# Kernel optimization log

Measured on AMD Instinct MI355X. Metric: run time of the kernel, lower is better.

Reference implementation:

```python
import functools
import jax, jax.numpy as jnp
from jax import lax
import numpy as np

D_MODEL = 4096
BATCH = 4
SEQ = 2048
DEPTH = 2
DEC_BATCH = 32
DEC_SEQ = 1
PAST_LEN = 16384

EPS = 1e-6
SWA_HD = 64
SWA_HQ = (D_MODEL // 2) // SWA_HD
SWA_KV = SWA_HQ // 8
SWA_G = SWA_HQ // SWA_KV
SWA_W = SWA_HQ * SWA_HD
SWA_KVW = SWA_KV * SWA_HD
WINDOW = 128
ROPE_THETA = 10000.0
GLA_H = 4
GLA_W = D_MODEL // 4
GLA_DV = GLA_W // GLA_H
GLA_DK = GLA_DV // 2
GLA_KW = GLA_H * GLA_DK
GLA_RANK = 16
GLA_TAU = 16.0
GLA_CHUNK = 64
MEM_LEN = 256
MEM_H = 4
MEM_W = D_MODEL // 4
MEM_HD = MEM_W // MEM_H
IN_SIZES = (SWA_W, SWA_KVW, SWA_KVW, SWA_W, GLA_KW, GLA_KW, GLA_W, GLA_RANK, GLA_W, MEM_W, MEM_W)
N_IN = int(sum(IN_SIZES))
SPLIT_IDX = [int(i) for i in np.cumsum(IN_SIZES)[:-1]]


def rmsnorm(x, g):
    xf = x.astype(jnp.float32)
    y = xf * lax.rsqrt(jnp.mean(xf * xf, axis=-1, keepdims=True) + EPS)
    return (y * g.astype(jnp.float32)).astype(x.dtype)


def rope(x, pos):
    half = x.shape[-1] // 2
    inv = ROPE_THETA ** (-jnp.arange(half, dtype=jnp.float32) / half)
    ang = pos.astype(jnp.float32)[:, None] * inv[None, :]
    cos, sin = jnp.cos(ang)[:, None, :], jnp.sin(ang)[:, None, :]
    xf = x.astype(jnp.float32)
    x1, x2 = xf[..., :half], xf[..., half:]
    return jnp.concatenate([x1 * cos - x2 * sin, x2 * cos + x1 * sin], axis=-1).astype(x.dtype)


def sink_softmax(s, mask, sinks):
    sk = sinks.astype(jnp.float32).reshape(SWA_KV, SWA_G, 1, 1)
    s = jnp.where(mask, s, -jnp.inf)
    m = jnp.maximum(jnp.max(s, axis=-1, keepdims=True), sk)
    p = jnp.exp(s - m)
    return p / (jnp.sum(p, axis=-1, keepdims=True) + jnp.exp(sk - m))


def swa_prompt(q, k, v, sinks):
    B, T = q.shape[:2]
    nb = T // WINDOW
    qb = q.reshape(B, nb, WINDOW, SWA_KV, SWA_G, SWA_HD)

    def band(t):
        tb = t.reshape(B, nb, WINDOW, SWA_KV, SWA_HD)
        prev = jnp.concatenate([jnp.zeros_like(tb[:, :1]), tb[:, :-1]], axis=1)
        return jnp.concatenate([prev, tb], axis=2)

    kw, vw = band(k), band(v)
    s = jnp.einsum('bnqkgd,bnskd->bnkgqs', qb, kw).astype(jnp.float32) * (SWA_HD ** -0.5)
    qi = jnp.arange(WINDOW)[:, None]
    sj = jnp.arange(2 * WINDOW)[None, :]
    diff = qi + WINDOW - sj
    blk = jnp.arange(nb)[:, None, None]
    mask = (diff >= 0) & (diff < WINDOW) & ((blk > 0) | (sj >= WINDOW))
    p = sink_softmax(s, mask[:, None, None], sinks)
    o = jnp.einsum('bnkgqs,bnskd->bnqkgd', p.astype(vw.dtype), vw).reshape(B, T, SWA_W)
    return o, k[:, T - WINDOW:], v[:, T - WINDOW:]


def swa_sample(q, k, v, sinks, kbuf, vbuf):
    B, T = q.shape[:2]
    WB = kbuf.shape[1]
    kall = jnp.concatenate([kbuf, k.astype(kbuf.dtype)], axis=1)
    vall = jnp.concatenate([vbuf, v.astype(vbuf.dtype)], axis=1)
    qpos = PAST_LEN + jnp.arange(T)
    kpos = PAST_LEN - WB + jnp.arange(WB + T)
    d = qpos[:, None] - kpos[None, :]
    mask = (d >= 0) & (d < WINDOW)
    qg = q.reshape(B, T, SWA_KV, SWA_G, SWA_HD)
    s = jnp.einsum('btkgd,bskd->bkgts', qg, kall.astype(q.dtype)).astype(jnp.float32) * (SWA_HD ** -0.5)
    p = sink_softmax(s, mask, sinks)
    o = jnp.einsum('bkgts,bskd->btkgd', p.astype(q.dtype), vall.astype(q.dtype)).reshape(B, T, SWA_W)
    return o, kall[:, -WB:], vall[:, -WB:]


def gla(q, k, v, g, s0):
    B, T = q.shape[:2]
    C = GLA_CHUNK if T >= GLA_CHUNK else T
    pad = (-T) % C
    n = (T + pad) // C

    def prep(t):
        t = jnp.pad(t.astype(jnp.float32), ((0, 0), (0, pad), (0, 0), (0, 0)))
        return jnp.moveaxis(t.reshape(B, n, C, *t.shape[2:]), 1, 0)

    qs, ks, vs, gs = prep(q * (GLA_DK ** -0.5)), prep(k), prep(v), prep(g)
    tri = jnp.tril(jnp.ones((C, C), dtype=bool))[None, :, :, None, None]

    def step(S, inp):
        qc, kc, vc, gc = inp
        b = jnp.cumsum(gc, axis=1)
        o_inter = jnp.einsum('bihk,bhkv->bihv', qc * jnp.exp(b), S)
        decay = jnp.exp(jnp.where(tri, b[:, :, None] - b[:, None, :], -jnp.inf))
        a = jnp.einsum('bihk,bjhk,bijhk->bijh', qc, kc, decay)
        o_intra = jnp.einsum('bijh,bjhv->bihv', a, vc)
        bl = b[:, -1]
        S = S * jnp.exp(bl)[..., None] + jnp.einsum('bjhk,bjhv->bhkv', kc * jnp.exp(bl[:, None] - b), vc)
        return S, o_inter + o_intra

    S, o = lax.scan(step, s0.astype(jnp.float32), (qs, ks, vs, gs))
    o = jnp.moveaxis(o, 0, 1).reshape(B, n * C, GLA_H, GLA_DV)[:, :T]
    return o, S.astype(s0.dtype)


def mem_kv(mem, g, w):
    B, M, _ = mem.shape
    h = rmsnorm(mem, g) @ w
    mk, mv = jnp.split(h, 2, axis=-1)
    return mk.reshape(B, M, MEM_H, MEM_HD), mv.reshape(B, M, MEM_H, MEM_HD)


def mem_attn(q, mk, mv):
    B, T = q.shape[:2]
    s = jnp.einsum('bthd,bmhd->bhtm', q, mk.astype(q.dtype)).astype(jnp.float32) * (MEM_HD ** -0.5)
    p = jax.nn.softmax(s, axis=-1)
    return jnp.einsum('bhtm,bmhd->bthd', p.astype(q.dtype), mv.astype(q.dtype)).reshape(B, T, MEM_W)


def mixer_layer(x, pos, mk, mv, swa_fn, gla_s0, norm_g, w_in, sinks, gla_w_gate, gla_b_gate, gla_norm_g, w_out):
    B, T, _ = x.shape
    h = rmsnorm(x, norm_g) @ w_in
    sq, sk, sv, sgate, gq, gk, gv, glr, ggate, mq, mgate = jnp.split(h, SPLIT_IDX, axis=-1)
    sq = rope(sq.reshape(B, T, SWA_HQ, SWA_HD), pos)
    sk = rope(sk.reshape(B, T, SWA_KV, SWA_HD), pos)
    sv = sv.reshape(B, T, SWA_KV, SWA_HD)
    o_swa, kbuf, vbuf = swa_fn(sq, sk, sv, sinks)
    glog = jax.nn.log_sigmoid((glr @ gla_w_gate + gla_b_gate).astype(jnp.float32)) / GLA_TAU
    o_gla, S = gla(gq.reshape(B, T, GLA_H, GLA_DK), gk.reshape(B, T, GLA_H, GLA_DK),
                   gv.reshape(B, T, GLA_H, GLA_DV), glog.reshape(B, T, GLA_H, GLA_DK), gla_s0)
    o_gla = rmsnorm(o_gla.astype(x.dtype), gla_norm_g.reshape(GLA_H, GLA_DV)).reshape(B, T, GLA_W)
    o_mem = mem_attn(mq.reshape(B, T, MEM_H, MEM_HD), mk, mv)
    y = jnp.concatenate([o_swa * jax.nn.silu(sgate), o_gla * jax.nn.silu(ggate),
                         o_mem * jax.nn.silu(mgate)], axis=-1) @ w_out
    return x + y, kbuf, vbuf, S


def setup_inputs(seed: int = 0) -> dict:
    key = jax.random.key(seed)
    ks = jax.random.split(key, 20)
    f32 = jnp.float32
    nrm = lambda k, shape, sc: jax.random.normal(k, shape, f32) * sc
    wb = min(WINDOW, PAST_LEN)
    return {
        "x_prompt": nrm(ks[0], (BATCH, SEQ, D_MODEL), 1.0),
        "mem_prompt": nrm(ks[1], (BATCH, MEM_LEN, D_MODEL), 1.0),
        "x_sample": nrm(ks[2], (DEC_BATCH, DEC_SEQ, D_MODEL), 1.0),
        "cache_swa_k": nrm(ks[3], (DEPTH, DEC_BATCH, wb, SWA_KV, SWA_HD), 1.0),
        "cache_swa_v": nrm(ks[4], (DEPTH, DEC_BATCH, wb, SWA_KV, SWA_HD), 1.0),
        "state_gla": nrm(ks[5], (DEPTH, DEC_BATCH, GLA_H, GLA_DK, GLA_DV), 0.3),
        "cache_mem_k": nrm(ks[6], (DEPTH, DEC_BATCH, MEM_LEN, MEM_H, MEM_HD), 1.0),
        "cache_mem_v": nrm(ks[7], (DEPTH, DEC_BATCH, MEM_LEN, MEM_H, MEM_HD), 1.0),
        "norm_g": 1.0 + nrm(ks[8], (DEPTH, D_MODEL), 0.02),
        "w_in": nrm(ks[9], (DEPTH, D_MODEL, N_IN), D_MODEL ** -0.5),
        "attn_sinks": nrm(ks[10], (DEPTH, SWA_HQ), 0.5),
        "gla_w_gate": nrm(ks[11], (DEPTH, GLA_RANK, GLA_KW), GLA_RANK ** -0.5),
        "gla_b_gate": nrm(ks[12], (DEPTH, GLA_KW), 0.1),
        "gla_norm_g": 1.0 + nrm(ks[13], (DEPTH, GLA_W), 0.02),
        "mem_norm_g": 1.0 + nrm(ks[14], (DEPTH, D_MODEL), 0.02),
        "w_mem_kv": nrm(ks[15], (DEPTH, D_MODEL, 2 * MEM_W), D_MODEL ** -0.5),
        "w_out": nrm(ks[16], (DEPTH, D_MODEL, D_MODEL), D_MODEL ** -0.5),
        "final_norm_g": 1.0 + nrm(ks[17], (D_MODEL,), 0.02),
    }


def reference(x_prompt, mem_prompt, x_sample, cache_swa_k, cache_swa_v, state_gla, cache_mem_k, cache_mem_v,
              norm_g, w_in, attn_sinks, gla_w_gate, gla_b_gate, gla_norm_g, mem_norm_g, w_mem_kv, w_out,
              final_norm_g):
    B, T = x_prompt.shape[:2]
    Bd, Td = x_sample.shape[:2]
    pos_p = jnp.arange(T)
    pos_s = PAST_LEN + jnp.arange(Td)
    xp, xs = x_prompt, x_sample
    kp_l, vp_l, sp_l, mkp_l, mvp_l, ks_l, vs_l, ss_l = [], [], [], [], [], [], [], []
    for l in range(DEPTH):
        lw = (norm_g[l], w_in[l], attn_sinks[l], gla_w_gate[l], gla_b_gate[l], gla_norm_g[l], w_out[l])
        mk_p, mv_p = mem_kv(mem_prompt, mem_norm_g[l], w_mem_kv[l])
        s0_p = jnp.zeros((B, GLA_H, GLA_DK, GLA_DV), xp.dtype)
        xp, kb, vb, Sp = mixer_layer(xp, pos_p, mk_p, mv_p, swa_prompt, s0_p, *lw)
        swa_s = functools.partial(swa_sample, kbuf=cache_swa_k[l], vbuf=cache_swa_v[l])
        xs, kbs, vbs, Ss = mixer_layer(xs, pos_s, cache_mem_k[l], cache_mem_v[l], swa_s, state_gla[l], *lw)
        kp_l.append(kb); vp_l.append(vb); sp_l.append(Sp); mkp_l.append(mk_p); mvp_l.append(mv_p)
        ks_l.append(kbs); vs_l.append(vbs); ss_l.append(Ss)
    y_prompt = rmsnorm(xp, final_norm_g)
    y_sample = rmsnorm(xs, final_norm_g)
    return (y_prompt, y_sample, jnp.stack(kp_l), jnp.stack(vp_l), jnp.stack(sp_l), jnp.stack(mkp_l),
            jnp.stack(mvp_l), jnp.stack(ks_l), jnp.stack(vs_l), jnp.stack(ss_l))
```

## Files before the change

### kernel.hip

```cpp
#include <hip/hip_runtime.h>
#include <hip/hip_cooperative_groups.h>
#include <cstdio>
#include <cstdint>
namespace cg = cooperative_groups;
#define MK_ONE_LAUNCH 1
namespace pg8 {
#define PG8_LAS __attribute__((address_space(3)))
typedef unsigned short bf16_t;
typedef short bf16x8 __attribute__((ext_vector_type(8)));
typedef float f32x4 __attribute__((ext_vector_type(4)));
typedef unsigned u32x4 __attribute__((ext_vector_type(4)));
constexpr int BM = 256, BK = 64, HALF = 128, HTB = HALF * BK * 2  , STAGE_BYTES = 8 * HTB, NXCD = 8, WGM = 8;

__host__ __device__ __forceinline__ int lds_byte(int r, int c) { const int st = (r >> 4) * 2 + (c >> 5), rr = r & 15, cc = c & 31, ob = rr * 64 + cc * 2; return st * 1024 + (ob ^ (((ob >> 9) & 1) << 5)); }
__host__ __device__ __forceinline__ void stage_rc(int b, int& R, int& C) { const int st = b / 1024, sb = b % 1024, swz = sb ^ (((sb >> 9) & 1) << 5); R = (st >> 1) * 16 + swz / 64; C = (st & 1) * 32 + (swz % 64) / 2; }
__host__ __device__ __forceinline__ int perm32(int rho) { const int n = rho >> 4, i = rho & 15; return 8 * (i >> 2) + 4 * n + (i & 3); }

struct Unit { int pm, pn; };
struct Gemm { const bf16_t* A; const bf16_t* Bt; int M, N, K; };

struct StaticOrder {
    int nM, nN, nwg, G, c;
    __host__ __device__ void init(int M, int N, int G_, int c_) { nM = M / BM; nN = N / BM; nwg = nM * nN; G = G_; c = c_; }
    __host__ __device__ bool next(int i, Unit& u) const {
// ... 610 lines not shown
        if (tok >= 0) {
            const bf16_t* src = H + (size_t)(b * SEQ + tok) * NP + kvh * 64 + half * 32;
#pragma unroll
            for (int i = 0; i < 4; ++i) { kv[i] = *(const u32x4*)(src + C_SK + i * 8); vv[i] = *(const u32x4*)(src + C_SV + i * 8); }
        }
#pragma unroll
        for (int i = 0; i < 4; ++i) *(u32x4*)(Ks + r * 72 + half * 32 + i * 8) = kv[i];
#pragma unroll
        for (int i = 0; i < 4; ++i)
#pragma unroll
            for (int e = 0; e < 4; ++e) {
                const unsigned wv = vv[i][e];
                Vt[(half * 32 + i * 8 + 2 * e) * 280 + r] = (bf16_t)(wv & 0xffffu);
                Vt[(half * 32 + i * 8 + 2 * e + 1) * 280 + r] = (bf16_t)(wv >> 16);
            }
        for (int i = tid; i < 576; i += 512) ((unsigned*)(Ks + 256 * 72))[i] = 0u;
        { const int d = tid >> 3, cc = 256 + (tid & 7) * 2; *(unsigned*)(Vt + d * 280 + cc) = 0u; }
    }
    __syncthreads();
    for (int g = 0; g < 8; ++g) {
        const int head = kvh * 8 + g;
        bf16x8 qf[2]; qf[0] = qc0; qf[1] = qc1;
        { const int hn = kvh * 8 + (g < 7 ? g + 1 : g);
          qc0 = *(const bf16x8*)(H + qrow * NP + C_SQ + hn * 64 + quad * 8); qc1 = *(const bf16x8*)(H + qrow * NP + C_SQ + hn * 64 + 32 + quad * 8); }
        u32x2 gwv[4];
#pragma unroll
        for (int mt = 0; mt < 4; ++mt) gwv[mt] = *(const u32x2*)(H + qrow * NP + C_SG + head * 64 + mt * 16 + quad * 4);
        f32x4 s[10];
#pragma unroll
        for (int i = 0; i < 10; ++i) {
            s[i] = (f32x4){0.f, 0.f, 0.f, 0.f};
            const bf16_t* kp = Ks + ((w + i) * 16 + c16) * 72 + quad * 8;
#pragma unroll
            for (int ks = 0; ks < 2; ++ks) s[i] = mfma16(*(const bf16x8*)(kp + ks * 32), qf[ks], s[i]);
        }
        const float sink = sinks[head];
        float mx = sink;
        int qiv = qi + 128 - (w * 16 + quad * 4); asm volatile("" : "+v"(qiv));
        const int lowlim = blk > 0 ? 0 : 128;
#pragma unroll
        for (int i = 0; i < 10; ++i)
#pragma unroll
            for (int j = 0; j < 4; ++j) {
                const int sj = (w + i) * 16 + quad * 4 + j, diff = qiv - (i * 16 + j);
                const bool valid = (unsigned)diff < 128u && sj >= lowlim;
                s[i][j] = valid ? s[i][j] : -INFINITY;
                mx = fmaxf(mx, s[i][j]);
            }
        mx = fmaxf(mx, __shfl_xor(mx, 16)); mx = fmaxf(mx, __shfl_xor(mx, 32));
        float sum = 0.f;
#pragma unroll
        for (int i = 0; i < 10; ++i)
#pragma unroll
            for (int j = 0; j < 4; ++j) { const float p = __expf(s[i][j] - mx); s[i][j] = p; sum += p; }
        sum += __shfl_xor(sum, 16); sum += __shfl_xor(sum, 32);
        sum += __expf(sink - mx);
        const float inv = __builtin_amdgcn_rcpf(sum);
        f32x4 o[4];
#pragma unroll
        for (int mt = 0; mt < 4; ++mt) o[mt] = (f32x4){0.f, 0.f, 0.f, 0.f};
#pragma unroll
        for (int st = 0; st < 5; ++st) {
            const bf16x8 pb = pack8(s[2 * st], s[2 * st + 1]);
#pragma unroll
            for (int mt = 0; mt < 4; ++mt) {
                const bf16_t* vp = Vt + (mt * 16 + c16) * 280 + (w + 2 * st) * 16 + quad * 4;
                o[mt] = mfma16(cat4(*(const s16x4*)vp, *(const s16x4*)(vp + 16)), pb, o[mt]);
            }
        }
#pragma unroll
        for (int mt = 0; mt < 4; ++mt) {
            const int d = mt * 16 + quad * 4;
            const u32x2 gw = gwv[mt];
            u32x2 ow;
            ow.x = pk2(o[mt][0] * inv * silu(bflo(gw.x)), o[mt][1] * inv * silu(bfhi(gw.x)));
            ow.y = pk2(o[mt][2] * inv * silu(bflo(gw.y)), o[mt][3] * inv * silu(bfhi(gw.y)));
            *(u32x2*)(Gt + qrow * DM + head * 64 + d) = ow;
        }
    }
}

DI void mem_unit(unsigned char* lds, const bf16_t* H, const bf16_t* MKV, bf16_t* Gt, int u, int tid) {
    const int qt = u & 15, h = (u >> 4) & 3, b = u >> 6;
    const int lane = tid & 63, w = tid >> 6, c16 = lane & 15, quad = lane >> 4;
    const size_t qrow = (size_t)(b * SEQ + qt * 128 + w * 16 + c16);
    const int srow = tid >> 3, seg = tid & 7;
    const bf16_t* ksrc = MKV + (size_t)(b * 256 + srow) * 2048 + h * 256 + seg * 32;
    const bf16_t* vsrc = MKV + (size_t)(b * 256 + lane) * 2048 + 1024 + h * 256 + w * 32;
#define MEM_KBUF(i) ((bf16_t*)(lds + (i) * 33792))
#define MEM_VBUF(i) ((bf16_t*)(lds + 67584 + (i) * 36864))
#define MEM_WRITE_K(buf) do { _Pragma("unroll") for (int i_ = 0; i_ < 4; ++i_) *(u32x4*)(MEM_KBUF(buf) + srow * 264 + seg * 32 + i_ * 8) = pre[i_]; } while (0)
#define MEM_WRITE_V(buf) do { _Pragma("unroll") for (int i_ = 0; i_ < 4; ++i_) _Pragma("unroll") for (int e_ = 0; e_ < 4; ++e_) { \
        MEM_VBUF(buf)[(w * 32 + i_ * 8 + 2 * e_) * 72 + lane] = (bf16_t)(pre[i_][e_] & 0xffffu); MEM_VBUF(buf)[(w * 32 + i_ * 8 + 2 * e_ + 1) * 72 + lane] = (bf16_t)(pre[i_][e_] >> 16); } } while (0)
#define MEM_LOAD_K(c) do { _Pragma("unroll") for (int i_ = 0; i_ < 4; ++i_) pre[i_] = *(const u32x4*)(ksrc + (size_t)(c) * 64 * 2048 + i_ * 8); } while (0)
#define MEM_LOAD_V(c) do { _Pragma("unroll") for (int i_ = 0; i_ < 4; ++i_) pre[i_] = *(const u32x4*)(vsrc + (size_t)(c) * 64 * 2048 + i_ * 8); } while (0)
    u32x4 pre[4];
    MEM_LOAD_K(0);
    bf16x8 qf[8];
#pragma unroll
    for (int ks = 0; ks < 8; ++ks) qf[ks] = *(const bf16x8*)(H + qrow * NP + C_MQ + h * 256 + ks * 32 + quad * 8);
    __syncthreads();
    MEM_WRITE_K(0); MEM_LOAD_K(1);
    f32x4 s[16];
#pragma unroll
    for (int c = 0; c < 4; ++c) {
        __syncthreads();
        if (c == 0) { MEM_WRITE_K(1); MEM_LOAD_K(2); }
        else if (c == 1) { MEM_WRITE_K(0); MEM_LOAD_K(3); }
        else if (c == 2) { MEM_WRITE_K(1); MEM_LOAD_V(0); }
        else { MEM_WRITE_V(0); MEM_LOAD_V(1); }
#pragma unroll
        for (int kt = 0; kt < 4; ++kt) {
            f32x4 a = {0.f, 0.f, 0.f, 0.f};
            const bf16_t* kp = MEM_KBUF(c & 1) + (kt * 16 + c16) * 264 + quad * 8;
#pragma unroll
            for (int ks = 0; ks < 8; ++ks) a = mfma16(*(const bf16x8*)(kp + ks * 32), qf[ks], a);
            s[c * 4 + kt] = a;
        }
    }
    u32x2 gwv[16];
#pragma unroll
    for (int mt = 0; mt < 16; ++mt) gwv[mt] = *(const u32x2*)(H + qrow * NP + C_MG + h * 256 + mt * 16 + quad * 4);
    float mx = -INFINITY;
#pragma unroll
    for (int i = 0; i < 16; ++i)
#pragma unroll
        for (int j = 0; j < 4; ++j) mx = fmaxf(mx, s[i][j]);
    mx = fmaxf(mx, __shfl_xor(mx, 16)); mx = fmaxf(mx, __shfl_xor(mx, 32));
    float sum = 0.f;
#pragma unroll
    for (int i = 0; i < 16; ++i)
#pragma unroll
        for (int j = 0; j < 4; ++j) { const float p = __expf(s[i][j] - mx); s[i][j] = p; sum += p; }
    sum += __shfl_xor(sum, 16); sum += __shfl_xor(sum, 32);
    const float inv = __builtin_amdgcn_rcpf(sum);
    bf16x8 pbv[8];
#pragma unroll
    for (int i = 0; i < 8; ++i) pbv[i] = pack8(s[2 * i], s[2 * i + 1]);
    f32x4 o[16];
#pragma unroll
    for (int mt = 0; mt < 16; ++mt) o[mt] = (f32x4){0.f, 0.f, 0.f, 0.f};
#pragma unroll
    for (int c = 0; c < 4; ++c) {
        __syncthreads();
        if (c == 0) { MEM_WRITE_V(1); MEM_LOAD_V(2); }
        else if (c == 1) { MEM_WRITE_V(0); MEM_LOAD_V(3); }
        else if (c == 2) { MEM_WRITE_V(1); }
#pragma unroll
        for (int st = 0; st < 2; ++st) {
            const bf16x8 pb = pbv[c * 2 + st];
#pragma unroll
            for (int mt = 0; mt < 16; ++mt) {
                const bf16_t* vp = MEM_VBUF(c & 1) + (mt * 16 + c16) * 72 + (2 * st) * 16 + quad * 4;
                o[mt] = mfma16(cat4(*(const s16x4*)vp, *(const s16x4*)(vp + 16)), pb, o[mt]);
            }
        }
    }
#pragma unroll
    for (int mt = 0; mt < 16; ++mt) {
        const int d = mt * 16 + quad * 4;
        const u32x2 gw = gwv[mt];
        u32x2 ow;
        ow.x = pk2(o[mt][0] * inv * silu(bflo(gw.x)), o[mt][1] * inv * silu(bfhi(gw.x)));
        ow.y = pk2(o[mt][2] * inv * silu(bflo(gw.y)), o[mt][3] * inv * silu(bfhi(gw.y)));
        *(u32x2*)(Gt + qrow * DM + 3072 + h * 256 + d) = ow;
    }
#undef MEM_KBUF
#undef MEM_VBUF
#undef MEM_WRITE_K
#undef MEM_WRITE_V
#undef MEM_LOAD_K
#undef MEM_LOAD_V
}

DI float logsig16(float z) { return (fminf(z, 0.f) - __logf(1.f + __expf(-fabsf(z)))) * 0.0625f; }

constexpr int GI_QS = 0, GI_AS = 17408, GI_VT = 26624, GI_BYTES = 63488;
DI void gla_prep_unit(unsigned char* lds, const bf16_t* H, const float* wg, const float* bg, f32x4* Ug, float* EBLg, unsigned char* IMG, int u, int tid) {
    const int ch = u & 31, h = (u >> 5) & 3, b = u >> 7;
    bf16_t* Qs = (bf16_t*)(lds + GI_QS);
    bf16_t* As = (bf16_t*)(lds + GI_AS);
    bf16_t* Vt = (bf16_t*)(lds + GI_VT);
    bf16_t* Ks = (bf16_t*)(lds + 63488);
    bf16_t* Kt = (bf16_t*)(lds + 80896);
    float* LR = (float*)(lds + 99328);
    float* WgL = (float*)(lds + 103424);
    float* GT = (float*)(lds + 111616);
    const int lane = tid & 63, w = tid >> 6, c16 = lane & 15, quad = lane >> 4;
    const size_t row0 = (size_t)(b * SEQ + ch * 64);
    __syncthreads();
    { const int i = tid >> 3, r2 = (tid & 7) * 2; const unsigned wv = *(const unsigned*)(H + (row0 + i) * NP + C_LR + r2); LR[i * 16 + r2] = bflo(wv); LR[i * 16 + r2 + 1] = bfhi(wv); }
#pragma unroll
    for (int r = 0; r < 4; ++r) { const int idx = tid + 512 * r; WgL[idx] = wg[(idx >> 7) * 512 + h * 128 + (idx & 127)]; }
    const int dk = tid & 127, ig = tid >> 7;
    const float bgc = bg[h * 128 + dk];
    unsigned short qr[16], kr[16];
#pragma unroll
    for (int ii = 0; ii < 16; ++ii) { const bf16_t* src = H + (row0 + ig * 16 + ii) * NP + h * 128 + dk; qr[ii] = src[C_GQ]; kr[ii] = src[C_GK]; }
    u32x4 vpre[4];
#pragma unroll
    for (int i = 0; i < 4; ++i) vpre[i] = *(const u32x4*)(H + (row0 + lane) * NP + C_GV + h * 256 + w * 32 + i * 8);
    __syncthreads();
    float bb[16];
    {
        float wgc[16];
#pragma unroll
        for (int r = 0; r < 16; ++r) wgc[r] = WgL[r * 128 + dk];
        float run = 0.f;
#pragma unroll
        for (int ii = 0; ii < 16; ++ii) {
            const int i = ig * 16 + ii;
            float z = bgc;
#pragma unroll
            for (int r = 0; r < 16; ++r) z += LR[i * 16 + r] * wgc[r];
            run += logsig16(z); bb[ii] = run;
        }
        GT[ig * 128 + dk] = run;
    }
#pragma unroll
    for (int i = 0; i < 4; ++i)
#pragma unroll
        for (int e = 0; e < 4; ++e) {
            Vt[(w * 32 + i * 8 + 2 * e) * 72 + lane] = (bf16_t)(vpre[i][e] & 0xffffu);
            Vt[(w * 32 + i * 8 + 2 * e + 1) * 72 + lane] = (bf16_t)(vpre[i][e] >> 16);
        }
    __syncthreads();
    {
        const float t0 = GT[dk], t1 = GT[128 + dk], t2 = GT[256 + dk], t3 = GT[384 + dk];
        const float bl = (t0 + t1) + (t2 + t3);
        const float off = (ig > 0 ? t0 : 0.f) + (ig > 1 ? t1 : 0.f) + (ig > 2 ? t2 : 0.f);
#pragma unroll
        for (int ii = 0; ii < 16; ++ii) {
            const int i = ig * 16 + ii;
            const float bv = off + bb[ii], q = bf2f(qr[ii]), k = bf2f(kr[ii]);
            Qs[i * 136 + dk] = f2bf(q * __expf(bv));
            Ks[i * 136 + dk] = f2bf(k * __expf(-bv));
            Kt[dk * 72 + i] = f2bf(k * __expf(bl - bv));
        }
        if (ig == 0) EBLg[(size_t)u * 128 + dk] = __expf(bl);
    }
    __syncthreads();
#pragma unroll
    for (int tt = 0; tt < 2; ++tt) {
        const int t = 2 * w + tt, mt = t >> 2, nt = t & 3;
        f32x4 a = {0.f, 0.f, 0.f, 0.f};
        if (nt <= mt) {
#pragma unroll
            for (int ks = 0; ks < 4; ++ks)
                a = mfma16(*(const bf16x8*)(Qs + (mt * 16 + c16) * 136 + ks * 32 + quad * 8), *(const bf16x8*)(Ks + (nt * 16 + c16) * 136 + ks * 32 + quad * 8), a);
        }
#pragma unroll
        for (int jj = 0; jj < 4; ++jj) { const int i = mt * 16 + quad * 4 + jj, j = nt * 16 + c16; As[i * 72 + j] = f2bf(j <= i ? a[jj] : 0.f); }
    }
#pragma unroll
    for (int kt = 0; kt < 8; ++kt) {
        f32x4 s0 = {0.f, 0.f, 0.f, 0.f}, s1 = {0.f, 0.f, 0.f, 0.f};
#pragma unroll
        for (int ks = 0; ks < 2; ++ks) {
            const bf16x8 a = *(const bf16x8*)(Kt + (kt * 16 + c16) * 72 + ks * 32 + quad * 8);
            s0 = mfma16(a, *(const bf16x8*)(Vt + ((2 * w) * 16 + c16) * 72 + ks * 32 + quad * 8), s0);
            s1 = mfma16(a, *(const bf16x8*)(Vt + ((2 * w + 1) * 16 + c16) * 72 + ks * 32 + quad * 8), s1);
        }
        Ug[((size_t)(u * 8 + kt) * 16 + 2 * w) * 64 + lane] = s0;
        Ug[((size_t)(u * 8 + kt) * 16 + 2 * w + 1) * 64 + lane] = s1;
    }
    __syncthreads();
    { u32x4* dst = (u32x4*)(IMG + (size_t)u * GI_BYTES); const u32x4* srcl = (const u32x4*)lds;
      for (int i = tid; i < GI_BYTES / 16; i += 512) dst[i] = srcl[i]; }
}
DI void gla_scan_task(const f32x4* Ug, const float* EBLg, u32x2* SF2, float* state_out, int t, int lane) {
    const int nt = t & 15, kt = (t >> 4) & 7, bh = t >> 7;
    const int c16 = lane & 15, quad = lane >> 4;
    f32x4 s0 = {0.f, 0.f, 0.f, 0.f};
    for (int n0 = 0; n0 < 32; n0 += 16) {
        f32x4 ev[16], uv[16];
#pragma unroll
        for (int j = 0; j < 16; ++j) {
            const size_t u = (size_t)bh * 32 + n0 + j;
            ev[j] = *(const f32x4*)(EBLg + u * 128 + kt * 16 + quad * 4);
            uv[j] = Ug[((u * 8 + kt) * 16 + nt) * 64 + lane];
        }
#pragma unroll
        for (int j = 0; j < 16; ++j) {
            const size_t u = (size_t)bh * 32 + n0 + j;
            u32x2 pk; pk.x = pk2(s0[0], s0[1]); pk.y = pk2(s0[2], s0[3]);
            SF2[(((u * 4 + (kt >> 1)) * 16 + nt) * 64 + lane) * 2 + (kt & 1)] = pk;
            s0 = s0 * ev[j] + uv[j];
        }
    }
#pragma unroll
    for (int jj = 0; jj < 4; ++jj) state_out[((size_t)bh * 128 + kt * 16 + quad * 4 + jj) * 256 + nt * 16 + c16] = s0[jj];
}
DI void gla_out_unit(unsigned char* lds, const bf16_t* H, bf16_t* Gt, const float* gng, const u32x4* SF, const unsigned char* IMG, int u, int tid) {
    const int ch = u & 31, h = (u >> 5) & 3, b = u >> 7;
    const bf16_t* Qs = (const bf16_t*)(lds + GI_QS);
    const bf16_t* As = (const bf16_t*)(lds + GI_AS);
    const bf16_t* Vt = (const bf16_t*)(lds + GI_VT);
    float* SSw = (float*)(lds + GI_BYTES);
    const int lane = tid & 63, w = tid >> 6, c16 = lane & 15, quad = lane >> 4;
    const size_t row0 = (size_t)(b * SEQ + ch * 64);
    unsigned short gtv[4][4][2];
#pragma unroll
    for (int mt = 0; mt < 4; ++mt)
#pragma unroll
        for (int jj = 0; jj < 4; ++jj)
#pragma unroll
            for (int n = 0; n < 2; ++n) gtv[mt][jj][n] = H[(row0 + mt * 16 + quad * 4 + jj) * NP + C_GG + h * 256 + (2 * w + n) * 16 + c16];
    __syncthreads();
    { const u32x4* src = (const u32x4*)(IMG + (size_t)u * GI_BYTES); u32x4* dstl = (u32x4*)lds;
      for (int i = tid; i < GI_BYTES / 16; i += 512) dstl[i] = src[i]; }
    bf16x8 sb[4][2];
#pragma unroll
    for (int ks = 0; ks < 4; ++ks)
#pragma unroll
        for (int n = 0; n < 2; ++n) sb[ks][n] = __builtin_bit_cast(bf16x8, SF[(((size_t)u * 4 + ks) * 16 + 2 * w + n) * 64 + lane]);
    __syncthreads();
    f32x4 o[4][2];
#pragma unroll
    for (int mt = 0; mt < 4; ++mt) {
        o[mt][0] = (f32x4){0.f, 0.f, 0.f, 0.f}; o[mt][1] = (f32x4){0.f, 0.f, 0.f, 0.f};
#pragma unroll
        for (int ks = 0; ks < 4; ++ks) {
            const bf16_t* qp = Qs + (mt * 16 + c16) * 136 + (2 * ks) * 16 + quad * 4;
            const bf16x8 a = cat4(*(const s16x4*)qp, *(const s16x4*)(qp + 16));
            o[mt][0] = mfma16(a, sb[ks][0], o[mt][0]); o[mt][1] = mfma16(a, sb[ks][1], o[mt][1]);
        }
#pragma unroll
        for (int ks = 0; ks < 2; ++ks) {
            const bf16x8 a = *(const bf16x8*)(As + (mt * 16 + c16) * 72 + ks * 32 + quad * 8);
#pragma unroll
            for (int n = 0; n < 2; ++n) o[mt][n] = mfma16(a, *(const bf16x8*)(Vt + ((2 * w + n) * 16 + c16) * 72 + ks * 32 + quad * 8), o[mt][n]);
        }
    }
#pragma unroll
    for (int mt = 0; mt < 4; ++mt)
#pragma unroll
        for (int jj = 0; jj < 4; ++jj) {
            float q = o[mt][0][jj] * o[mt][0][jj] + o[mt][1][jj] * o[mt][1][jj];
            q += __shfl_xor(q, 1); q += __shfl_xor(q, 2); q += __shfl_xor(q, 4); q += __shfl_xor(q, 8);
            if (c16 == 0) SSw[w * 64 + mt * 16 + quad * 4 + jj] = q;
        }
    __syncthreads();
    const float gn0 = gng[h * 256 + (2 * w) * 16 + c16], gn1 = gng[h * 256 + (2 * w + 1) * 16 + c16];
#pragma unroll
    for (int mt = 0; mt < 4; ++mt)
#pragma unroll
        for (int jj = 0; jj < 4; ++jj) {
            const int i = mt * 16 + quad * 4 + jj;
            float tot = 0.f;
#pragma unroll
            for (int ww = 0; ww < 8; ++ww) tot += SSw[ww * 64 + i];
            const float rs = __builtin_amdgcn_rsqf(tot * (1.f / 256.f) + EPS);
#pragma unroll
            for (int n = 0; n < 2; ++n) {
                const int dv = (2 * w + n) * 16 + c16;
                const float gate = bf2f(gtv[mt][jj][n]);
                Gt[(row0 + i) * DM + 2048 + h * 256 + dv] = f2bf(o[mt][n][jj] * rs * (n ? gn1 : gn0) * silu(gate));
            }
        }
}

DI void s_swa_unit(unsigned char* lds, const bf16_t* H, bf16_t* Gt, const float* ck, const float* cv, const float* sinks, float* kout, float* vout, int u, int tid) {
    const int kvh = u & 3, b = u >> 2;
    float* Kl = (float*)lds;
    float* Vl = Kl + 128 * 65;
    float* Ql = Vl + 128 * 64;
    float* Pl = Ql + 512;
    const int lane = tid & 63, w = tid >> 6;
    const bf16_t* hrow = H + (size_t)(TP + b) * NP;
    __syncthreads();
    {
        float kr[16], vr[16];
#pragma unroll
        for (int i = 0; i < 16; ++i) {
            const int kk = w + 8 * i;
            if (kk < 127) { const size_t o = ((size_t)(b * 128 + kk + 1) * 4 + kvh) * 64 + lane; kr[i] = ck[o]; vr[i] = cv[o]; }
            else { const int p = 2 * (lane & 31) + (lane >> 5); kr[i] = bf2f(hrow[C_SK + kvh * 64 + p]); vr[i] = bf2f(hrow[C_SV + kvh * 64 + lane]); }
        }
#pragma unroll
        for (int i = 0; i < 16; ++i) {
            const int kk = w + 8 * i;
            if (kk < 127) { const size_t oo = ((size_t)(b * 128 + kk) * 4 + kvh) * 64 + lane; kout[oo] = kr[i]; vout[oo] = vr[i]; }
            Kl[kk * 65 + lane] = kr[i]; Vl[kk * 64 + lane] = vr[i];
        }
    }
    { const int p = 2 * (lane & 31) + (lane >> 5); Ql[w * 64 + lane] = bf2f(hrow[C_SQ + (kvh * 8 + w) * 64 + p]); }
    __syncthreads();
    float s0 = 0.f, s1 = 0.f;
    for (int d = 0; d < 64; ++d) { const float qd = Ql[w * 64 + d]; s0 += qd * Kl[lane * 65 + d]; s1 += qd * Kl[(lane + 64) * 65 + d]; }
    const float sink = sinks[kvh * 8 + w];
    const float mx = fmaxf(wave_max(fmaxf(s0, s1)), sink);
    const float p0 = __expf(s0 - mx), p1 = __expf(s1 - mx);
    const float inv = __builtin_amdgcn_rcpf(wave_sum(p0 + p1) + __expf(sink - mx));
// ... 126 lines not shown
    bf16_t* XN = (bf16_t*)(ws + WS_XN);
    bf16_t* Hb = (bf16_t*)(ws + WS_H);
    bf16_t* Gt = (bf16_t*)(ws + WS_G);
    float* X1 = (float*)(ws + WS_X1);
    float* rope = (float*)(ws + WS_ROPE);
    float* RSq = (float*)(ws + WS_RS);
    const float* x_prompt = a.in[0]; const float* mem_prompt = a.in[1]; const float* x_sample = a.in[2];
    volatile LAS unsigned* bst = (volatile LAS unsigned*)((LAS unsigned char*)lds + (LDS_BYTES - 16));
    if (threadIdx.x < 4) bst[threadIdx.x] = 0u;
    __syncthreads();
    XcdBarrier xbar = xcd_barrier_post((unsigned*)(ws + WS_CTL), bst);
#define GRID_SYNC() xcd_barrier(xbar)

    if (a.ph_lo == 0) {
        int tidp = threadIdx.x; asm volatile("" : "+v"(tidp));
        const int tid = tidp, lane = tid & 63, wave = __builtin_amdgcn_readfirstlane(tid >> 6);
        for (int rep0 = 0; rep0 <= DUP_P0; ++rep0) if (PHM(0)) {
            float* scr = (float*)(lds + wave * 16640);
            const int gw = bid * 8 + wave, NGW = G * 8;
            constexpr int I_IN = 64 * 153, I_OUT = 64 * 64, I_MEM = 64 * 32, I_L = I_IN + I_OUT + I_MEM;
            auto mk_item = [&](int it) {
                TrItem t; const int l = it / I_L; int r = it - l * I_L;
                if (r < I_IN) { t.W = a.in[9] + (size_t)l * DM * NIN; t.WT = (bf16_t*)(ws + WS_WIN + l * SZ_WIN); t.N = NIN; t.item = r; t.inmap = 1; return t; }
                r -= I_IN;
                if (r < I_OUT) { t.W = a.in[16] + (size_t)l * DM * DM; t.WT = (bf16_t*)(ws + WS_WOUT + l * SZ_WOUT); t.N = DM; t.item = r; t.inmap = 0; return t; }
                r -= I_OUT;
                t.W = a.in[15] + (size_t)l * DM * 2048; t.WT = (bf16_t*)(ws + WS_WMEM + l * SZ_WMEM); t.N = 2048; t.item = r; t.inmap = 0; return t;
            };
            {
                int it = gw;
                f32x4 tv[16];
                TrItem cur = mk_item(it < 2 * I_L ? it : 0);
                if (it < 2 * I_L) tr_load(cur, tv, lane);
                while (it < 2 * I_L) {
                    const int nx = it + NGW;
                    f32x4 tn[16]; TrItem nxt = cur;
                    if (nx < 2 * I_L) { nxt = mk_item(nx); tr_load(nxt, tn, lane); }
                    tr_store(cur, tv, scr, lane);
#pragma unroll
                    for (int i = 0; i < 16; ++i) tv[i] = tn[i];
                    cur = nxt; it = nx;
                }
            }
            for (int i = bid * 512 + tid; i < 2 * 240 * 512; i += G * 512) {
                const int l = i / (240 * 512), r = i - l * 240 * 512;
                ((u32x4*)(ws + WS_WIN + l * SZ_WIN + (size_t)NIN * DM * 2))[r] = (u32x4){0u, 0u, 0u, 0u};
            }
            for (int i = bid * 512 + tid; i < 2049 * 32; i += G * 512) rope_entry(rope, i);
            for (int i = bid * 512 + tid; i < 2 * MR; i += G * 512) RSq[i] = 0.f;
            for (int m = gw; m < MREAL + 2048; m += NGW) {
                if (m < TP) norm_row(x_prompt + (size_t)m * DM, a.in[8], XN + (size_t)m * DM, nullptr, lane);
                else if (m < MREAL) norm_row(x_sample + (size_t)(m - TP) * DM, a.in[8], XN + (size_t)m * DM, nullptr, lane);
                else { const int mm = m - MREAL, l = mm >> 10, r = mm & 1023;
                       norm_row(mem_prompt + (size_t)r * DM, a.in[14] + l * DM, (bf16_t*)(ws + WS_MN + l * SZ_MN) + (size_t)r * DM, nullptr, lane); }
            }
        }
        if (a.ph_hi > 1) GRID_SYNC();
        if (a.ph_hi > 1000) cg::this_grid().sync();
    }
    for (int ph = a.ph_lo < 1 ? 1 : a.ph_lo, rep = 0; ph < a.ph_hi; ) {
        int tidp = threadIdx.x; asm volatile("" : "+v"(tidp));
        const int tid = tidp, lane = tid & 63, wave = __builtin_amdgcn_readfirstlane(tid >> 6);
        {
            const int l = (ph - 1) / 6, k = (ph - 1) % 6;
            if (k == 5 && l == 0) { ++ph; continue; }
            if (k == 0) {
                if (PHM(1)) {
                    pg8::Gemm g{XN, (const bf16_t*)(ws + WS_WIN + l * SZ_WIN), TP, NP, DM};
                    pg8::StaticOrder S; S.init(TP, NP, G, bid);
                    EpiIn E{Hb, rope, a.out + O_KP + (size_t)l * 131072, a.out + O_VP + (size_t)l * 131072, l == 0 ? nullptr : RSq};
                    pg8::gemm_phase<EpiIn, pg8::StaticOrder, true, true>((PG8_LAS unsigned char*)lds, g, S, E);
                }
                if (PHM(2)) {
                    pg8::Gemm g{(const bf16_t*)(ws + WS_MN + l * SZ_MN), (const bf16_t*)(ws + WS_WMEM + l * SZ_WMEM), 1024, 2048, DM};
                    const int nwg1 = (TP / 256) * (NP / 256);
                    pg8::StaticOrder S; S.init(1024, 2048, G, (bid + G - (nwg1 % G)) % G);
                    EpiMem E{(bf16_t*)(ws + WS_MKV + l * SZ_MKV), a.out + O_MKP + (size_t)l * 1048576, a.out + O_MVP + (size_t)l * 1048576};
                    pg8::gemm_phase<EpiMem, pg8::StaticOrder, true, true>((PG8_LAS unsigned char*)lds, g, S, E);
                }
            } else if (k >= 1 && k <= 3) {
                const float* sinks = a.in[10] + l * 32;
                const float* wg = a.in[11] + l * 16 * 512; const float* bg = a.in[12] + l * 512; const float* gng = a.in[13] + l * 1024;
                const bf16_t* MKV = (const bf16_t*)(ws + WS_MKV + l * SZ_MKV);
                f32x4* Ug = (f32x4*)(ws + WS_U); u32x4* SF = (u32x4*)(ws + WS_SF); unsigned char* IMG = ws + WS_IMG; float* EBLg = (float*)(ws + WS_EBL);
                unsigned* qctr = (unsigned*)(ws + WS_CTL) + 8192 + (ph * 2 + rep) * 64;
#define QUEUE_LOOP_BEGIN(NTOT) { int u = bid; while (u < (NTOT)) { unsigned nxt_ = 0u; if (threadIdx.x == 0) nxt_ = atomicAdd(qctr, 1u) + (unsigned)G;
#define QUEUE_LOOP_END() __syncthreads(); if (threadIdx.x == 0) bst[2] = nxt_; __syncthreads(); u = (int)bst[2]; } }
                if (k == 1) {
                    EpiInS ES{Hb, rope, a.out + O_KS + (size_t)l * 1048576, a.out + O_VS + (size_t)l * 1048576, l == 0 ? nullptr : RSq};
                    QUEUE_LOOP_BEGIN(256 + 512 + NP / 32)
                        int tid = tidp; asm volatile("" : "+v"(tid));
                        if (u < 256) { if (PHM(4)) mem_unit(lds, Hb, MKV, Gt, u, tid); }
                        else if (u < 768) { if (PHM(3)) gla_prep_unit(lds, Hb, wg, bg, Ug, EBLg, IMG, u - 256, tid); }
                        else skinny_task<EpiInS>(lds, XN + (size_t)TP * DM, (const bf16_t*)(ws + WS_WIN + l * SZ_WIN), u - 768, tid, ES);
                    QUEUE_LOOP_END()
                } else if (k == 2) {
                    const bool dsel = (DUP_SEL != 0 && rep == 1 && ph == DUP_PH);
                    if (PHM(3) && (!dsel || DUP_SEL == 5)) { for (int tt = bid * 8 + wave; tt < 2048; tt += G * 8) gla_scan_task(Ug, EBLg, (u32x2*)SF, a.out + O_SP + (size_t)l * 524288, tt, lane); }
                    QUEUE_LOOP_BEGIN(256 + 384)
                        int tid = tidp; asm volatile("" : "+v"(tid));
                        const int utype = u < 256 ? 1 : (u < 384 ? 2 : (u < 512 ? 3 : 4));
                        if (dsel && utype != DUP_SEL) {}
                        else if (u < 256) { if (PHM(5)) swa_unit(lds, Hb, Gt, sinks, u, tid); }
                        else if (!PHM(6)) {}
                        else if (u < 384) s_mem_unit(lds, Hb, Gt, a.in[6] + (size_t)l * 8388608, a.in[7] + (size_t)l * 8388608, u - 256, tid);
                        else if (u < 512) s_gla_unit(lds, Hb, Gt, wg, bg, gng, a.in[5] + (size_t)l * 4194304, a.out + O_SS + (size_t)l * 4194304, u - 384, tid);
                        else s_swa_unit(lds, Hb, Gt, a.in[3] + (size_t)l * 1048576, a.in[4] + (size_t)l * 1048576, sinks, a.out + O_KS + (size_t)l * 1048576, a.out + O_VS + (size_t)l * 1048576, u - 512, tid);
                    QUEUE_LOOP_END()
                } else {
                    EpiResS ES{l == 0 ? x_sample : X1 + (size_t)TP * DM, (l == 0 ? X1 : a.out) + (size_t)TP * DM, l == 0 ? a.in[8] + DM : a.in[17], XN, RSq + l * MR, l};
                    QUEUE_LOOP_BEGIN(512 + DM / 32)
                        int tid = tidp; asm volatile("" : "+v"(tid));
                        if (u < 512) { if (PHM(3)) gla_out_unit(lds, Hb, Gt, gng, SF, IMG, u, tid); }
                        else skinny_task<EpiResS>(lds, Gt + (size_t)TP * DM, (const bf16_t*)(ws + WS_WOUT + l * SZ_WOUT), u - 512, tid, ES);
                    QUEUE_LOOP_END()
                }
                __syncthreads();
            } else if (k == 4) { if (PHM(7)) {
                pg8::Gemm g{Gt, (const bf16_t*)(ws + WS_WOUT + l * SZ_WOUT), TP, DM, DM};
                PanelOrder S; S.init(G, bid);
                if (l == 0) {
                    EpiRes E{x_prompt, X1, a.in[8] + DM, XN, RSq, 0};
                    pg8::gemm_phase<EpiRes, PanelOrder, true, true>((PG8_LAS unsigned char*)lds, g, S, E);
                } else {
                    if (bid < TS) {
                        const int row = TP + bid;
                        const float rs = __builtin_amdgcn_rsqf(RSq[MR + row] * (1.f / DM) + EPS);
                        f32x4* yr = (f32x4*)(a.out + (size_t)row * DM);
                        const f32x4 y0 = yr[tid], y1 = yr[tid + 512];
                        yr[tid] = y0 * rs; yr[tid + 512] = y1 * rs;
                    }
                    EpiFin E{X1, a.out, a.in[17], RSq + MR, (unsigned*)(ws + WS_CTL) + 4096};
                    pg8::gemm_phase<EpiFin, PanelOrder, true, true>((PG8_LAS unsigned char*)lds, g, S, E);
                }
            } } else if (PHM(8)) {
                const int gw = bid * 8 + wave, NGW = G * 8;
                for (int m = gw; m < MREAL; m += NGW) {
                    if (l == 0) norm_row(X1 + (size_t)m * DM, a.in[8] + DM, XN + (size_t)m * DM, nullptr, lane);
                    else {
                        const float rs = __builtin_amdgcn_rsqf(RSq[MR + m] * (1.f / DM) + EPS);
                        f32x4* yr = (f32x4*)(a.out + (size_t)m * DM) + lane;
                        f32x4 yv[16];
#pragma unroll
                        for (int j = 0; j < 16; ++j) yv[j] = yr[64 * j];
#pragma unroll
                        for (int j = 0; j < 16; ++j) yr[64 * j] = yv[j] * rs;
                    }
                }
            }
        }
        if (ph + 1 < a.ph_hi) { GRID_SYNC(); if (DUP_SYNC) { GRID_SYNC(); } }
        if (DUP_PH != 0 && ph == DUP_PH && rep == 0) rep = 1; else ++ph;
    }
}

extern "C" void kernel_launch(void* const* d_in, const int* in_sizes, int n_in, void* d_out, int out_size, void* d_ws, size_t ws_size, hipStream_t stream) {
    static int grid = 0;
    if (grid == 0) {
        if (n_in != 18 || (size_t)out_size != O_END || ws_size < WS_END) { fprintf(stderr, "kernel_launch: unexpected shapes (n_in %d, out %d, ws %zu); nothing launched\n", n_in, out_size, ws_size); grid = -1; return; }
        int dev = 0, cus = 0, per_cu = 0;
        if (hipGetDevice(&dev) != hipSuccess || hipDeviceGetAttribute(&cus, hipDeviceAttributeMultiprocessorCount, dev) != hipSuccess) { grid = -1; return; }
        if (hipFuncSetAttribute((const void*)mk_fwd, hipFuncAttributeMaxDynamicSharedMemorySize, LDS_BYTES) != hipSuccess) { fprintf(stderr, "kernel_launch: hipFuncSetAttribute failed\n"); grid = -1; return; }
        if (hipOccupancyMaxActiveBlocksPerMultiprocessor(&per_cu, (const void*)mk_fwd, 512, LDS_BYTES) != hipSuccess || per_cu < 1) { fprintf(stderr, "kernel_launch: occupancy query says %d\n", per_cu); per_cu = 1; }
        (void)hipGetLastError();
        grid = cus * per_cu;
    }
    if (grid < 0) return;
// ... 17 lines not shown
```

Before: 2.306 ms.

## Single-buffer mem-attn LDS, store GLA chunk states as bf16, shrink saved LDS image

The memory cross-attention unit drops LDS double buffering for K/V tiles and uses one buffer with an extra barrier per chunk, reducing the LDS footprint. The GLA prep unit now writes its per-chunk intra-state contributions (Ug) as packed bf16 instead of fp32, halving that workspace traffic for the scan, which unpacks them. The saved LDS image is truncated so it excludes the V-transpose region, and the later GLA unit reloads V from H and transposes it locally instead of copying it from the image. The trade-offs are less load/compute overlap in mem_unit and lower precision for the chunk-state contributions.

New measurement: 2.262 ms. No clear change (-1.9%).

```diff
diff --git a/kernel.hip b/kernel.hip
--- a/kernel.hip
+++ b/kernel.hip
@@ -716,37 +716,37 @@
 
 DI void mem_unit(unsigned char* lds, const bf16_t* H, const bf16_t* MKV, bf16_t* Gt, int u, int tid) {
     const int qt = u & 15, h = (u >> 4) & 3, b = u >> 6;
+    bf16_t* Kc = (bf16_t*)lds;
+    bf16_t* Vc = (bf16_t*)(lds + 33792);
     const int lane = tid & 63, w = tid >> 6, c16 = lane & 15, quad = lane >> 4;
     const size_t qrow = (size_t)(b * SEQ + qt * 128 + w * 16 + c16);
     const int srow = tid >> 3, seg = tid & 7;
     const bf16_t* ksrc = MKV + (size_t)(b * 256 + srow) * 2048 + h * 256 + seg * 32;
     const bf16_t* vsrc = MKV + (size_t)(b * 256 + lane) * 2048 + 1024 + h * 256 + w * 32;
-#define MEM_KBUF(i) ((bf16_t*)(lds + (i) * 33792))
-#define MEM_VBUF(i) ((bf16_t*)(lds + 67584 + (i) * 36864))
-#define MEM_WRITE_K(buf) do { _Pragma("unroll") for (int i_ = 0; i_ < 4; ++i_) *(u32x4*)(MEM_KBUF(buf) + srow * 264 + seg * 32 + i_ * 8) = pre[i_]; } while (0)
-#define MEM_WRITE_V(buf) do { _Pragma("unroll") for (int i_ = 0; i_ < 4; ++i_) _Pragma("unroll") for (int e_ = 0; e_ < 4; ++e_) { \
-        MEM_VBUF(buf)[(w * 32 + i_ * 8 + 2 * e_) * 72 + lane] = (bf16_t)(pre[i_][e_] & 0xffffu); MEM_VBUF(buf)[(w * 32 + i_ * 8 + 2 * e_ + 1) * 72 + lane] = (bf16_t)(pre[i_][e_] >> 16); } } while (0)
-#define MEM_LOAD_K(c) do { _Pragma("unroll") for (int i_ = 0; i_ < 4; ++i_) pre[i_] = *(const u32x4*)(ksrc + (size_t)(c) * 64 * 2048 + i_ * 8); } while (0)
-#define MEM_LOAD_V(c) do { _Pragma("unroll") for (int i_ = 0; i_ < 4; ++i_) pre[i_] = *(const u32x4*)(vsrc + (size_t)(c) * 64 * 2048 + i_ * 8); } while (0)
     u32x4 pre[4];
-    MEM_LOAD_K(0);
+#pragma unroll
+    for (int i = 0; i < 4; ++i) pre[i] = *(const u32x4*)(ksrc + i * 8);
     bf16x8 qf[8];
 #pragma unroll
     for (int ks = 0; ks < 8; ++ks) qf[ks] = *(const bf16x8*)(H + qrow * NP + C_MQ + h * 256 + ks * 32 + quad * 8);
-    __syncthreads();
-    MEM_WRITE_K(0); MEM_LOAD_K(1);
     f32x4 s[16];
 #pragma unroll
     for (int c = 0; c < 4; ++c) {
         __syncthreads();
-        if (c == 0) { MEM_WRITE_K(1); MEM_LOAD_K(2); }
-        else if (c == 1) { MEM_WRITE_K(0); MEM_LOAD_K(3); }
-        else if (c == 2) { MEM_WRITE_K(1); MEM_LOAD_V(0); }
-        else { MEM_WRITE_V(0); MEM_LOAD_V(1); }
+#pragma unroll
+        for (int i = 0; i < 4; ++i) *(u32x4*)(Kc + srow * 264 + seg * 32 + i * 8) = pre[i];
+        if (c < 3) {
+#pragma unroll
+            for (int i = 0; i < 4; ++i) pre[i] = *(const u32x4*)(ksrc + (size_t)(c + 1) * 64 * 2048 + i * 8);
+        } else {
+#pragma unroll
+            for (int i = 0; i < 4; ++i) pre[i] = *(const u32x4*)(vsrc + i * 8);
+        }
+        __syncthreads();
 #pragma unroll
         for (int kt = 0; kt < 4; ++kt) {
             f32x4 a = {0.f, 0.f, 0.f, 0.f};
-            const bf16_t* kp = MEM_KBUF(c & 1) + (kt * 16 + c16) * 264 + quad * 8;
+            const bf16_t* kp = Kc + (kt * 16 + c16) * 264 + quad * 8;
 #pragma unroll
             for (int ks = 0; ks < 8; ++ks) a = mfma16(*(const bf16x8*)(kp + ks * 32), qf[ks], a);
             s[c * 4 + kt] = a;
@@ -777,15 +777,24 @@
 #pragma unroll
     for (int c = 0; c < 4; ++c) {
         __syncthreads();
-        if (c == 0) { MEM_WRITE_V(1); MEM_LOAD_V(2); }
-        else if (c == 1) { MEM_WRITE_V(0); MEM_LOAD_V(3); }
-        else if (c == 2) { MEM_WRITE_V(1); }
+#pragma unroll
+        for (int i = 0; i < 4; ++i)
+#pragma unroll
+            for (int e = 0; e < 4; ++e) {
+                Vc[(w * 32 + i * 8 + 2 * e) * 72 + lane] = (bf16_t)(pre[i][e] & 0xffffu);
+                Vc[(w * 32 + i * 8 + 2 * e + 1) * 72 + lane] = (bf16_t)(pre[i][e] >> 16);
+            }
+        if (c < 3) {
+#pragma unroll
+            for (int i = 0; i < 4; ++i) pre[i] = *(const u32x4*)(vsrc + (size_t)(c + 1) * 64 * 2048 + i * 8);
+        }
+        __syncthreads();
 #pragma unroll
         for (int st = 0; st < 2; ++st) {
             const bf16x8 pb = pbv[c * 2 + st];
 #pragma unroll
             for (int mt = 0; mt < 16; ++mt) {
-                const bf16_t* vp = MEM_VBUF(c & 1) + (mt * 16 + c16) * 72 + (2 * st) * 16 + quad * 4;
+                const bf16_t* vp = Vc + (mt * 16 + c16) * 72 + (2 * st) * 16 + quad * 4;
                 o[mt] = mfma16(cat4(*(const s16x4*)vp, *(const s16x4*)(vp + 16)), pb, o[mt]);
             }
         }
@@ -799,18 +808,12 @@
         ow.y = pk2(o[mt][2] * inv * silu(bflo(gw.y)), o[mt][3] * inv * silu(bfhi(gw.y)));
         *(u32x2*)(Gt + qrow * DM + 3072 + h * 256 + d) = ow;
     }
-#undef MEM_KBUF
-#undef MEM_VBUF
-#undef MEM_WRITE_K
-#undef MEM_WRITE_V
-#undef MEM_LOAD_K
-#undef MEM_LOAD_V
 }
 
 DI float logsig16(float z) { return (fminf(z, 0.f) - __logf(1.f + __expf(-fabsf(z)))) * 0.0625f; }
 
-constexpr int GI_QS = 0, GI_AS = 17408, GI_VT = 26624, GI_BYTES = 63488;
-DI void gla_prep_unit(unsigned char* lds, const bf16_t* H, const float* wg, const float* bg, f32x4* Ug, float* EBLg, unsigned char* IMG, int u, int tid) {
+constexpr int GI_QS = 0, GI_AS = 17408, GI_VT = 26624, GI_BYTES = 63488, GI_IMG = 26624;
+DI void gla_prep_unit(unsigned char* lds, const bf16_t* H, const float* wg, const float* bg, u32x2* Ug, float* EBLg, unsigned char* IMG, int u, int tid) {
     const int ch = u & 31, h = (u >> 5) & 3, b = u >> 7;
     bf16_t* Qs = (bf16_t*)(lds + GI_QS);
     bf16_t* As = (bf16_t*)(lds + GI_AS);
@@ -895,14 +898,14 @@
             s0 = mfma16(a, *(const bf16x8*)(Vt + ((2 * w) * 16 + c16) * 72 + ks * 32 + quad * 8), s0);
             s1 = mfma16(a, *(const bf16x8*)(Vt + ((2 * w + 1) * 16 + c16) * 72 + ks * 32 + quad * 8), s1);
         }
-        Ug[((size_t)(u * 8 + kt) * 16 + 2 * w) * 64 + lane] = s0;
-        Ug[((size_t)(u * 8 + kt) * 16 + 2 * w + 1) * 64 + lane] = s1;
-    }
-    __syncthreads();
-    { u32x4* dst = (u32x4*)(IMG + (size_t)u * GI_BYTES); const u32x4* srcl = (const u32x4*)lds;
-      for (int i = tid; i < GI_BYTES / 16; i += 512) dst[i] = srcl[i]; }
-}
-DI void gla_scan_task(const f32x4* Ug, const float* EBLg, u32x2* SF2, float* state_out, int t, int lane) {
+        { u32x2 p0, p1; p0.x = pk2(s0[0], s0[1]); p0.y = pk2(s0[2], s0[3]); p1.x = pk2(s1[0], s1[1]); p1.y = pk2(s1[2], s1[3]);
+          Ug[((size_t)(u * 8 + kt) * 16 + 2 * w) * 64 + lane] = p0; Ug[((size_t)(u * 8 + kt) * 16 + 2 * w + 1) * 64 + lane] = p1; }
+    }
+    __syncthreads();
+    { u32x4* dst = (u32x4*)(IMG + (size_t)u * GI_IMG); const u32x4* srcl = (const u32x4*)lds;
+      for (int i = tid; i < GI_IMG / 16; i += 512) dst[i] = srcl[i]; }
+}
+DI void gla_scan_task(const u32x2* Ug, const float* EBLg, u32x2* SF2, float* state_out, int t, int lane) {
     const int nt = t & 15, kt = (t >> 4) & 7, bh = t >> 7;
     const int c16 = lane & 15, quad = lane >> 4;
     f32x4 s0 = {0.f, 0.f, 0.f, 0.f};
@@ -912,7 +915,7 @@
         for (int j = 0; j < 16; ++j) {
             const size_t u = (size_t)bh * 32 + n0 + j;
             ev[j] = *(const f32x4*)(EBLg + u * 128 + kt * 16 + quad * 4);
-            uv[j] = Ug[((u * 8 + kt) * 16 + nt) * 64 + lane];
+            { const u32x2 p = Ug[((u * 8 + kt) * 16 + nt) * 64 + lane]; uv[j] = (f32x4){bflo(p.x), bfhi(p.x), bflo(p.y), bfhi(p.y)}; }
         }
 #pragma unroll
         for (int j = 0; j < 16; ++j) {
@@ -940,9 +943,20 @@
         for (int jj = 0; jj < 4; ++jj)
 #pragma unroll
             for (int n = 0; n < 2; ++n) gtv[mt][jj][n] = H[(row0 + mt * 16 + quad * 4 + jj) * NP + C_GG + h * 256 + (2 * w + n) * 16 + c16];
-    __syncthreads();
-    { const u32x4* src = (const u32x4*)(IMG + (size_t)u * GI_BYTES); u32x4* dstl = (u32x4*)lds;
-      for (int i = tid; i < GI_BYTES / 16; i += 512) dstl[i] = src[i]; }
+    u32x4 vpre[4];
+#pragma unroll
+    for (int i = 0; i < 4; ++i) vpre[i] = *(const u32x4*)(H + (row0 + lane) * NP + C_GV + h * 256 + w * 32 + i * 8);
+    __syncthreads();
+    { const u32x4* src = (const u32x4*)(IMG + (size_t)u * GI_IMG); u32x4* dstl = (u32x4*)lds;
+      for (int i = tid; i < GI_IMG / 16; i += 512) dstl[i] = src[i]; }
+    { bf16_t* Vw = (bf16_t*)(lds + GI_VT);
+#pragma unroll
+      for (int i = 0; i < 4; ++i)
+#pragma unroll
+          for (int e = 0; e < 4; ++e) {
+              Vw[(w * 32 + i * 8 + 2 * e) * 72 + lane] = (bf16_t)(vpre[i][e] & 0xffffu);
+              Vw[(w * 32 + i * 8 + 2 * e + 1) * 72 + lane] = (bf16_t)(vpre[i][e] >> 16);
+          } }
     bf16x8 sb[4][2];
 #pragma unroll
     for (int ks = 0; ks < 4; ++ks)
@@ -1235,7 +1249,7 @@
                 const float* sinks = a.in[10] + l * 32;
                 const float* wg = a.in[11] + l * 16 * 512; const float* bg = a.in[12] + l * 512; const float* gng = a.in[13] + l * 1024;
                 const bf16_t* MKV = (const bf16_t*)(ws + WS_MKV + l * SZ_MKV);
-                f32x4* Ug = (f32x4*)(ws + WS_U); u32x4* SF = (u32x4*)(ws + WS_SF); unsigned char* IMG = ws + WS_IMG; float* EBLg = (float*)(ws + WS_EBL);
+                u32x2* Ug = (u32x2*)(ws + WS_U); u32x4* SF = (u32x4*)(ws + WS_SF); unsigned char* IMG = ws + WS_IMG; float* EBLg = (float*)(ws + WS_EBL);
                 unsigned* qctr = (unsigned*)(ws + WS_CTL) + 8192 + (ph * 2 + rep) * 64;
 #define QUEUE_LOOP_BEGIN(NTOT) { int u = bid; while (u < (NTOT)) { unsigned nxt_ = 0u; if (threadIdx.x == 0) nxt_ = atomicAdd(qctr, 1u) + (unsigned)G;
 #define QUEUE_LOOP_END() __syncthreads(); if (threadIdx.x == 0) bst[2] = nxt_; __syncthreads(); u = (int)bst[2]; } }
```
